# Kernel optimization log

Hardware: AMD Instinct MI355X
Metric: run time of the kernel (lower is better)

The kernel has to match this reference:

```python
"""Hybrid bidirectional encoder trunk (Hymba-style parallel head groups).

Each layer applies a pre-RMSNorm mixing sub-layer and then a pre-RMSNorm channel sub-layer. In the mixing sub-layer, ONE combined input projection is split into:
  * 4 head groups of a chunked gMLP spatial-gating unit: u * (W_s v + b), with a full 128x128 position-mixing matrix per group inside each 128-token chunk;
  * 4 heads of multi-head latent attention: low-rank q / kv latents and a shared decoupled rotary key, over all positions in both directions.
The group outputs are RMS-normalised, concatenated and passed through ONE output projection. The channel sub-layer is a dense squared-ReLU MLP. The trunk ends with a final RMSNorm.

Inputs:  x_prompt (BATCH, SEQ, D_MODEL), x_sample (DEC_BATCH, DEC_SEQ, D_MODEL), plus weights stacked over DEPTH.
Outputs: (y_prompt (BATCH, SEQ, D_MODEL), y_sample (DEC_BATCH, DEC_SEQ, D_MODEL)).
"""
import jax, jax.numpy as jnp
from jax import lax

D_MODEL = 1024
BATCH = 8
SEQ = 4096
DEPTH = 1
DEC_BATCH = 32
DEC_SEQ = 2048

MIX_WIDTH = D_MODEL
A_WIDTH = MIX_WIDTH // 2
A_HEADS = 4
A_HEAD_DIM = A_WIDTH // A_HEADS
CHUNK = 128
B_HEADS = 4
NOPE_DIM = 128
ROPE_DIM = 64
V_DIM = 128
QK_DIM = NOPE_DIM + ROPE_DIM
B_WIDTH = B_HEADS * V_DIM
Q_RANK = 384
KV_RANK = 256
IN_COLS = 2 * A_WIDTH + Q_RANK + KV_RANK + ROPE_DIM
D_FF = 4 * D_MODEL
Q_BLOCK = 128
ROPE_BASE = 10000.0
EPS = 1e-6
ATTN_SCALE = QK_DIM ** -0.5


def rms_norm(x, g):
    xf = x.astype(jnp.float32)
    y = xf * lax.rsqrt(jnp.mean(xf * xf, axis=-1, keepdims=True) + EPS)
    return (y * g.astype(jnp.float32)).astype(x.dtype)


def rope_tables(seq):
    inv = 1.0 / (ROPE_BASE ** (jnp.arange(0, ROPE_DIM, 2, dtype=jnp.float32) / ROPE_DIM))
    ang = jnp.arange(seq, dtype=jnp.float32)[:, None] * inv[None, :]
    return jnp.cos(ang), jnp.sin(ang)


def apply_rope(x, cos, sin):
    x1, x2 = jnp.split(x.astype(jnp.float32), 2, axis=-1)
    c = cos[None, :, None, :]
    s = sin[None, :, None, :]
    return jnp.concatenate([x1 * c - x2 * s, x1 * s + x2 * c], axis=-1).astype(x.dtype)


def chunked_spatial_gating(u, v, sgu_norm, w_spatial, b_spatial):
    bsz, seq, _ = u.shape
    n_chunks = seq // CHUNK
    v = rms_norm(v.reshape(bsz, seq, A_HEADS, A_HEAD_DIM), sgu_norm.reshape(A_HEADS, A_HEAD_DIM))
    v = v.reshape(bsz, n_chunks, CHUNK, A_HEADS, A_HEAD_DIM)
    s = jnp.einsum('hpq,bcqhd->bcphd', w_spatial, v) + b_spatial.T[None, None, :, :, None]
    return u * s.reshape(bsz, seq, A_WIDTH)


def latent_attention(c_q, c_kv, k_rope, q_norm, w_uq, kv_norm, w_ukv, cos, sin):
    bsz, seq, _ = c_q.shape
    q = jnp.einsum('bsr,rn->bsn', rms_norm(c_q, q_norm), w_uq).reshape(bsz, seq, B_HEADS, QK_DIM)
    kv = jnp.einsum('bsr,rn->bsn', rms_norm(c_kv, kv_norm), w_ukv).reshape(bsz, seq, B_HEADS, NOPE_DIM + V_DIM)
    q_nope, q_pe = q[..., :NOPE_DIM], q[..., NOPE_DIM:]
    k_nope, v = kv[..., :NOPE_DIM], kv[..., NOPE_DIM:]
    q_pe = apply_rope(q_pe, cos, sin)
    k_pe = apply_rope(k_rope[:, :, None, :], cos, sin)
    q = jnp.concatenate([q_nope, q_pe], axis=-1) * ATTN_SCALE
    k = jnp.concatenate([k_nope, jnp.broadcast_to(k_pe, (bsz, seq, B_HEADS, ROPE_DIM))], axis=-1)
    q_blocks = q.reshape(bsz, seq // Q_BLOCK, Q_BLOCK, B_HEADS, QK_DIM).transpose(1, 0, 2, 3, 4)

    def attend(qb):
        sc = jnp.einsum('bqhd,bkhd->bhqk', qb, k).astype(jnp.float32)
        p = jax.nn.softmax(sc, axis=-1).astype(v.dtype)
        return jnp.einsum('bhqk,bkhd->bqhd', p, v)

    o = lax.map(attend, q_blocks)
    return o.transpose(1, 0, 2, 3, 4).reshape(bsz, seq, B_WIDTH)


def encoder_layer(x, norm_mix, w_in, sgu_norm, w_spatial, b_spatial, q_norm, w_uq, kv_norm, w_ukv,
                  out_norm_a, out_norm_b, w_out, norm_ffn, w_ff1, w_ff2, cos, sin):
    h = rms_norm(x, norm_mix)
    z = jnp.einsum('bsd,dn->bsn', h, w_in)
    uv = jax.nn.gelu(z[..., :2 * A_WIDTH])
    u, v = uv[..., :A_WIDTH], uv[..., A_WIDTH:]
    o = 2 * A_WIDTH
    c_q = z[..., o:o + Q_RANK]
    o = o + Q_RANK
    c_kv = z[..., o:o + KV_RANK]
    o = o + KV_RANK
    k_rope = z[..., o:o + ROPE_DIM]
    y_a = chunked_spatial_gating(u, v, sgu_norm, w_spatial, b_spatial)
    y_b = latent_attention(c_q, c_kv, k_rope, q_norm, w_uq, kv_norm, w_ukv, cos, sin)
    y = jnp.concatenate([rms_norm(y_a, out_norm_a), rms_norm(y_b, out_norm_b)], axis=-1)
    x = x + jnp.einsum('bsm,md->bsd', y, w_out)
    h = rms_norm(x, norm_ffn)
    f = jnp.square(jax.nn.relu(jnp.einsum('bsd,df->bsf', h, w_ff1)))
    return x + jnp.einsum('bsf,fd->bsd', f, w_ff2)


def run_trunk(x, norm_mix, w_in, sgu_norm, w_spatial, b_spatial, q_norm, w_uq, kv_norm, w_ukv,
              out_norm_a, out_norm_b, w_out, norm_ffn, w_ff1, w_ff2, norm_final):
    cos, sin = rope_tables(x.shape[1])
    for l in range(DEPTH):
        x = encoder_layer(x, norm_mix[l], w_in[l], sgu_norm[l], w_spatial[l], b_spatial[l],
                          q_norm[l], w_uq[l], kv_norm[l], w_ukv[l], out_norm_a[l], out_norm_b[l],
                          w_out[l], norm_ffn[l], w_ff1[l], w_ff2[l], cos, sin)
    return rms_norm(x, norm_final)


def setup_inputs(seed: int = 0) -> dict:
    key = jax.random.key(seed)
    ks = jax.random.split(key, 20)
    f32 = jnp.float32

    def nrm(k, shape, scale):
        return jax.random.normal(k, shape, dtype=f32) * scale

    def gain(k, shape):
        return 1.0 + 0.02 * jax.random.normal(k, shape, dtype=f32)

    L = DEPTH
    return {
        "x_prompt": jax.random.normal(ks[0], (BATCH, SEQ, D_MODEL), dtype=f32),
        "x_sample": jax.random.normal(ks[1], (DEC_BATCH, DEC_SEQ, D_MODEL), dtype=f32),
        "norm_mix": gain(ks[2], (L, D_MODEL)),
        "w_in": nrm(ks[3], (L, D_MODEL, IN_COLS), D_MODEL ** -0.5),
        "sgu_norm": gain(ks[4], (L, A_WIDTH)),
        "w_spatial": nrm(ks[5], (L, A_HEADS, CHUNK, CHUNK), CHUNK ** -0.5),
        "b_spatial": 1.0 + 0.1 * jax.random.normal(ks[6], (L, A_HEADS, CHUNK), dtype=f32),
        "q_norm": gain(ks[7], (L, Q_RANK)),
        "w_uq": nrm(ks[8], (L, Q_RANK, B_HEADS * QK_DIM), Q_RANK ** -0.5),
        "kv_norm": gain(ks[9], (L, KV_RANK)),
        "w_ukv": nrm(ks[10], (L, KV_RANK, B_HEADS * (NOPE_DIM + V_DIM)), KV_RANK ** -0.5),
        "out_norm_a": gain(ks[11], (L, A_WIDTH)),
        "out_norm_b": gain(ks[12], (L, B_WIDTH)),
        "w_out": nrm(ks[13], (L, MIX_WIDTH, D_MODEL), MIX_WIDTH ** -0.5),
        "norm_ffn": gain(ks[14], (L, D_MODEL)),
        "w_ff1": nrm(ks[15], (L, D_MODEL, D_FF), D_MODEL ** -0.5),
        "w_ff2": nrm(ks[16], (L, D_FF, D_MODEL), D_FF ** -0.5),
        "norm_final": gain(ks[17], (D_MODEL,)),
    }


def reference(x_prompt, x_sample, norm_mix, w_in, sgu_norm, w_spatial, b_spatial, q_norm, w_uq,
              kv_norm, w_ukv, out_norm_a, out_norm_b, w_out, norm_ffn, w_ff1, w_ff2, norm_final):
    y_prompt = run_trunk(x_prompt, norm_mix, w_in, sgu_norm, w_spatial, b_spatial, q_norm, w_uq,
                         kv_norm, w_ukv, out_norm_a, out_norm_b, w_out, norm_ffn, w_ff1, w_ff2, norm_final)
    y_sample = run_trunk(x_sample, norm_mix, w_in, sgu_norm, w_spatial, b_spatial, q_norm, w_uq,
                         kv_norm, w_ukv, out_norm_a, out_norm_b, w_out, norm_ffn, w_ff1, w_ff2, norm_final)
    return (y_prompt, y_sample)
```

## Files before the change

kernel.hip:

```cpp
#include <hip/hip_runtime.h>
#include <hip/hip_cooperative_groups.h>
#include <cstdio>
#include <cstdint>
namespace pg8 {
#define PG8_LAS __attribute__((address_space(3)))
typedef unsigned short bf16_t;
typedef short bf16x8 __attribute__((ext_vector_type(8)));
typedef float f32x4 __attribute__((ext_vector_type(4)));
typedef unsigned u32x4 __attribute__((ext_vector_type(4)));
constexpr int BM = 256, BK = 64, HALF = 128, HTB = HALF * BK * 2  , STAGE_BYTES = 8 * HTB, NXCD = 8, WGM = 8;

__host__ __device__ __forceinline__ int lds_byte(int r, int c) { const int st = (r >> 4) * 2 + (c >> 5), rr = r & 15, cc = c & 31, ob = rr * 64 + cc * 2; return st * 1024 + (ob ^ (((ob >> 9) & 1) << 5)); }
__host__ __device__ __forceinline__ void stage_rc(int b, int& R, int& C) { const int st = b / 1024, sb = b % 1024, swz = sb ^ (((sb >> 9) & 1) << 5); R = (st >> 1) * 16 + swz / 64; C = (st & 1) * 32 + (swz % 64) / 2; }
__host__ __device__ __forceinline__ int perm32(int rho) { const int n = rho >> 4, i = rho & 15; return 8 * (i >> 2) + 4 * n + (i & 3); }

struct Unit { int pm, pn; };
struct Gemm { const bf16_t* A; const bf16_t* Bt; int M, N, K, lda, ldb; };

struct StaticOrder {
    int nM, nN, nwg, G, c;
    __host__ __device__ void init(int M, int N, int G_, int c_) { nM = M / BM; nN = N / BM; nwg = nM * nN; G = G_; c = c_; }
    __host__ __device__ bool next(int i, Unit& u) const {
        const long L = (long)i * G + c; if (L >= nwg) return false;
        int wgid = (int)L; { const int q = nwg / NXCD, r = nwg % NXCD, xcd = wgid % NXCD, off = wgid / NXCD; wgid = (xcd < r ? xcd * (q + 1) : r * (q + 1) + (xcd - r) * q) + off; }
// ... 54 lines not shown
    __device__ __forceinline__ void operator()(const f32x4 (&acc)[2][2][4][2], const Unit& u, int wr, int wc, int fr, int fq) const {
        asm volatile("" : "+v"(fr), "+v"(fq));
        const int row0 = u.pm * BM + wr * 64 + fr; const float QS = 0.07216878364870322f * 1.4426950408889634f;
#pragma unroll
        for (int ai = 0; ai < 2; ++ai)
#pragma unroll
            for (int m = 0; m < 4; ++m) { const int row = row0 + ai * HALF + m * 16;
                float part = 0.f; if (fq < 3) part = sum4(*(const f32x4*)(stat1 + (size_t)row * 20 + 4 * fq));
                part = fq_sum(part); const float rs = __builtin_amdgcn_rsqf(part * (1.0f / 384.0f) + 1e-6f) * QS; const int pos = row_pos(row);
#pragma unroll
                for (int bj = 0; bj < 2; ++bj) { const int col8 = u.pn * BM + bj * HALF + wc * 32 + 8 * fq; const int d = col8 % 192;
                    f32x4 v0 = acc[ai][bj][m][0] * rs, v1 = acc[ai][bj][m][1] * rs;
                    { const bool pe = d >= 128; const int i0 = pe ? (d - 128) >> 1 : 0; f32x4 c = *(const f32x4*)(ropec + pos * 32 + i0), s = *(const f32x4*)(ropes + pos * 32 + i0);
                      if (!pe) { c = (f32x4){1.f, 1.f, 1.f, 1.f}; s = (f32x4){0.f, 0.f, 0.f, 0.f}; }
                      const f32x4 a = v0, b = v1;
                      v0[0] = a[0] * c[0] - a[1] * s[0]; v0[1] = a[0] * s[0] + a[1] * c[0]; v0[2] = a[2] * c[1] - a[3] * s[1]; v0[3] = a[2] * s[1] + a[3] * c[1];
                      v1[0] = b[0] * c[2] - b[1] * s[2]; v1[1] = b[0] * s[2] + b[1] * c[2]; v1[2] = b[2] * c[3] - b[3] * s[3]; v1[3] = b[2] * s[3] + b[3] * c[3]; }
                    *(u32x4*)(Q + (size_t)row * 768 + col8) = pack8(v0, v1); } }
    }
};
struct EpiKV {
    static constexpr bool PERM = true, AFTER_DRAIN = false;
    bf16_t* KF; bf16_t* VF; const float* stat1;
    __device__ __forceinline__ void operator()(const f32x4 (&acc)[2][2][4][2], const Unit& u, int wr, int wc, int fr, int fq) const {
        asm volatile("" : "+v"(fr), "+v"(fq));
        const int row0 = u.pm * BM + wr * 64 + fr;
#pragma unroll
        for (int ai = 0; ai < 2; ++ai)
#pragma unroll
            for (int m = 0; m < 4; ++m) { const int row = row0 + ai * HALF + m * 16;
                float part = 0.f; if (fq < 2) part = sum4(*(const f32x4*)(stat1 + (size_t)row * 20 + 12 + 4 * fq));
                part = fq_sum(part); const float rs = __builtin_amdgcn_rsqf(part * (1.0f / 256.0f) + 1e-6f);
#pragma unroll
                for (int bj = 0; bj < 2; ++bj) { const int cin = wc * 32 + 8 * fq;
                    const f32x4 v0 = acc[ai][bj][m][0] * rs, v1 = acc[ai][bj][m][1] * rs;
                    bf16_t* dst = (u.pn < 2) ? KF + (size_t)row * 768 + (2 * u.pn + bj) * 192 + cin : VF + (size_t)row * 512 + (2 * (u.pn - 2) + bj) * 128 + cin;
                    *(u32x4*)dst = pack8(v0, v1); } }
    }
};
struct EpiX1 {
    static constexpr bool PERM = true, AFTER_DRAIN = false;
    const float* xp; const float* xs; float* X1; bf16_t* XB; float* stat2;
    __device__ __forceinline__ void operator()(const f32x4 (&acc)[2][2][4][2], const Unit& u, int wr, int wc, int fr, int fq) const {
        asm volatile("" : "+v"(fr), "+v"(fq));
        const int row0 = u.pm * BM + wr * 64 + fr;
        const float* xb = (u.pm < 128) ? xp : xs; const size_t xsub = (u.pm < 128) ? 0 : (size_t)32768 * 1024;
#pragma unroll
        for (int ai = 0; ai < 2; ++ai)
#pragma unroll
            for (int m = 0; m < 4; ++m) { const int row = row0 + ai * HALF + m * 16; float ss = 0.f;
#pragma unroll
                for (int bj = 0; bj < 2; ++bj) { const size_t off = (size_t)row * 1024 + u.pn * BM + bj * HALF + wc * 32 + 8 * fq;
                    const f32x4 v0 = acc[ai][bj][m][0] + *(const f32x4*)(xb + (off - xsub)), v1 = acc[ai][bj][m][1] + *(const f32x4*)(xb + (off - xsub) + 4);
                    *(f32x4*)(X1 + off) = v0; *(f32x4*)(X1 + off + 4) = v1; *(u32x4*)(XB + off) = pack8(v0, v1); ss += sumsq8(v0, v1); }
                ss = fq_sum(ss); if (fq == 0) stat2[(size_t)row * 16 + u.pn * 4 + wc] = ss; }
    }
};
struct EpiF {
    static constexpr bool PERM = true, AFTER_DRAIN = false;
    bf16_t* F; const float* stat2;
    __device__ __forceinline__ void operator()(const f32x4 (&acc)[2][2][4][2], const Unit& u, int wr, int wc, int fr, int fq) const {
        asm volatile("" : "+v"(fr), "+v"(fq));
        const int row0 = u.pm * BM + wr * 64 + fr;
#pragma unroll
        for (int ai = 0; ai < 2; ++ai)
#pragma unroll
            for (int m = 0; m < 4; ++m) { const int row = row0 + ai * HALF + m * 16;
                const float part = fq_sum(sum4(*(const f32x4*)(stat2 + (size_t)row * 16 + 4 * fq))); const float rs = __builtin_amdgcn_rsqf(part * (1.0f / 1024.0f) + 1e-6f);
#pragma unroll
                for (int bj = 0; bj < 2; ++bj) { const size_t off = (size_t)row * 4096 + u.pn * BM + bj * HALF + wc * 32 + 8 * fq;
                    f32x4 v0 = acc[ai][bj][m][0] * rs, v1 = acc[ai][bj][m][1] * rs;
#pragma unroll
                    for (int e = 0; e < 4; ++e) { const float a = fmaxf(v0[e], 0.f), b = fmaxf(v1[e], 0.f); v0[e] = a * a; v1[e] = b * b; }
                    *(u32x4*)(F + off) = pack8(v0, v1); } }
    }
};
struct EpiX2 {
    static constexpr bool PERM = true, AFTER_DRAIN = false;
    float* X;
    __device__ __forceinline__ void operator()(const f32x4 (&acc)[2][2][4][2], const Unit& u, int wr, int wc, int fr, int fq) const {
        asm volatile("" : "+v"(fr), "+v"(fq));
        const int row0 = u.pm * BM + wr * 64 + fr;
#pragma unroll
        for (int ai = 0; ai < 2; ++ai)
#pragma unroll
            for (int m = 0; m < 4; ++m) { const int row = row0 + ai * HALF + m * 16;
#pragma unroll
                for (int bj = 0; bj < 2; ++bj) { const size_t off = (size_t)row * 1024 + u.pn * BM + bj * HALF + wc * 32 + 8 * fq;
                    const f32x4 v0 = acc[ai][bj][m][0] + *(const f32x4*)(X + off), v1 = acc[ai][bj][m][1] + *(const f32x4*)(X + off + 4);
                    *(f32x4*)(X + off) = v0; *(f32x4*)(X + off + 4) = v1; } }
    }
};
template <class Epi, class Sched, bool ALIGN_EPI = false, bool SP2 = false>
__device__ __forceinline__ void gemm_phase(PG8_LAS unsigned char* lds, const Gemm g, const Sched& S, const Epi& E) {
    int tid_ = threadIdx.x; asm volatile("" : "+v"(tid_));
    const int tid = tid_, wid = __builtin_amdgcn_readfirstlane(tid >> 6), lane = tid & 63, wr = wid >> 2, wc = wid & 3, fr = lane & 15, fq = lane >> 4;
    const int K = g.K, nt = K / BK;
    unsigned voffA[2], voffB[2];
#pragma unroll
    for (int i = 0; i < 2; ++i) { int R, C; stage_rc(tid * 16 + i * 8192, R, C); const int Rb = Epi::PERM ? ((R & ~31) + perm32(R & 31)) : R;
        voffA[i] = (unsigned)(R * g.lda + C) * 2u; voffB[i] = (unsigned)(Rb * g.ldb + C) * 2u; }
    const size_t kstep = (size_t)(BK * 2);
    const size_t hstepA = (size_t)HALF * g.lda * 2, hstepB = (size_t)HALF * g.ldb * 2;
    const size_t tstepA = 2 * hstepA, tstepB = 2 * hstepB;
    const unsigned ldsw = (unsigned)wid * 1024u;
    const int aoff = lds_byte(wr * 64 + fr, fq * 8), boff = lds_byte(wc * 32 + fr, fq * 8);
#define PG8_SA(b, h) (((b) * 2 + (h)) * HTB)
#define PG8_SB(b, h) ((4 + (b) * 2 + (h)) * HTB)
#define PG8_STAGE(bufoff, gbase, voff) do { _Pragma("unroll") for (int _i = 0; _i < 2; ++_i) \
        __builtin_amdgcn_global_load_lds((const unsigned*)((const char*)(gbase) + (voff)[_i]), (PG8_LAS unsigned*)(lds + (bufoff) + ldsw + _i * 8192), 16, 0, 0); } while (0)
#define PG8_LDA(dst, b, h) do { _Pragma("unroll") for (int m = 0; m < 4; ++m) _Pragma("unroll") for (int k = 0; k < 2; ++k) dst[m][k] = *(const PG8_LAS bf16x8*)(lds + PG8_SA(b, h) + aoff + m * 2048 + k * 1024); } while (0)
#define PG8_LDB(dst, b, h) do { _Pragma("unroll") for (int n = 0; n < 2; ++n) _Pragma("unroll") for (int k = 0; k < 2; ++k) dst[n][k] = *(const PG8_LAS bf16x8*)(lds + PG8_SB(b, h) + boff + n * 2048 + k * 1024); } while (0)
#define PG8_MMA(ai, bj, At, Bt) do { __builtin_amdgcn_s_setprio(1); _Pragma("unroll") for (int m = 0; m < 4; ++m) _Pragma("unroll") for (int n = 0; n < 2; ++n) _Pragma("unroll") for (int k = 0; k < 2; ++k) \
        acc[ai][bj][m][n] = __builtin_amdgcn_mfma_f32_16x16x32_bf16(Bt[n][k], At[m][k], acc[ai][bj][m][n], 0, 0, 0); __builtin_amdgcn_s_setprio(0); } while (0)
#define PG8_WAIT_V(n) asm volatile("s_waitcnt vmcnt(" #n ")" ::: "memory")
#define PG8_WAIT_L(n) asm volatile("s_waitcnt lgkmcnt(" #n ")" ::: "memory")
#define PG8_BAR __builtin_amdgcn_s_barrier()
#define PG8_SCHED __builtin_amdgcn_sched_barrier(0)
    Unit cur, nxt; int ui = 0;
    if (!S.next(0, cur)) return;
    f32x4 acc[2][2][4][2];
#pragma unroll
    for (int a = 0; a < 2; ++a)
#pragma unroll
        for (int b = 0; b < 2; ++b)
#pragma unroll
            for (int m = 0; m < 4; ++m)
#pragma unroll
                for (int n = 0; n < 2; ++n) acc[a][b][m][n] = (f32x4){0.f, 0.f, 0.f, 0.f};
    bf16x8 At[4][2], B0[2][2], B1[2][2];
    const char* cA = (const char*)g.A + (size_t)cur.pm * tstepA; const char* cB = (const char*)g.Bt + (size_t)cur.pn * tstepB;
    S.a_ready(cur);
    if constexpr (SP2) {
        PG8_STAGE(PG8_SB(0, 0), cB, voffB); PG8_STAGE(PG8_SB(0, 1), cB + hstepB, voffB); PG8_STAGE(PG8_SA(0, 0), cA, voffA); PG8_STAGE(PG8_SA(0, 1), cA + hstepA, voffA);
        if (wr == 1) PG8_BAR;
        PG8_WAIT_V(2); PG8_BAR;
        PG8_STAGE(PG8_SB(1, 0), cB + kstep, voffB); PG8_STAGE(PG8_SA(1, 0), cA + kstep, voffA); PG8_STAGE(PG8_SB(1, 1), cB + hstepB + kstep, voffB);
        PG8_WAIT_V(6); PG8_BAR;
    } else {
        PG8_STAGE(PG8_SB(0, 0), cB, voffB); PG8_STAGE(PG8_SA(0, 0), cA, voffA); PG8_STAGE(PG8_SB(0, 1), cB + hstepB, voffB); PG8_STAGE(PG8_SA(0, 1), cA + hstepA, voffA);
        if (wr == 1) PG8_BAR;
        PG8_WAIT_V(4); PG8_BAR;
        PG8_STAGE(PG8_SB(1, 0), cB + kstep, voffB); PG8_STAGE(PG8_SA(1, 0), cA + kstep, voffA); PG8_STAGE(PG8_SB(1, 1), cB + hstepB + kstep, voffB);
// ... 202 lines not shown
  if (hi == 0) li_l[r32] = l_reg; asm volatile("s_waitcnt lgkmcnt(0)" ::: "memory");
  bf16_t* stg = (bf16_t*)(lds + SHM_ATTN) + wid * 4096;
#pragma unroll
  for (int r = 0; r < 16; ++r) { const int orow = crow(r, hi); const float rl = __builtin_amdgcn_rcpf(li_l[orow]);
#pragma unroll
    for (int d0 = 0; d0 < 4; ++d0) stg[orow * 128 + d0 * 32 + r32] = (bf16_t)(cvtpk(o[d0][r] * rl, 0.f) & 0xffffu); }
  asm volatile("s_waitcnt lgkmcnt(0)" ::: "memory");
  int le = threadIdx.x & 63; asm volatile("" : "+v"(le));
  bf16_t* Yw = Yb + (long)(wid * QBLK + (le >> 4)) * LDY + (le & 15) * 8; float* sq_l = ws + 64;
#pragma unroll
  for (int i = 0; i < 8; ++i) { const u32x4 v = *(const u32x4*)(stg + (i * 4 + (le >> 4)) * 128 + (le & 15) * 8); float s = 0.f;
#pragma unroll
    for (int e = 0; e < 4; ++e) { const float a = __uint_as_float(v[e] << 16), b = __uint_as_float(v[e] & 0xffff0000u); s += a * a + b * b; }
    s += __shfl_xor(s, 1); s += __shfl_xor(s, 2); s += __shfl_xor(s, 4); s += __shfl_xor(s, 8);
    if ((le & 15) == 0) sq_l[i * 4 + (le >> 4)] += s;
    *(u32x4*)(Yw + (long)(i * 4) * LDY) = v; }
  __syncthreads();
#undef SLOAD
#undef SWRITE
#undef SWAIT
#undef RESC
}
__device__ __forceinline__ void attn_unit(const bf16_t* Q, const bf16_t* KF, const bf16_t* VF, bf16_t* Y, const float* gb, int rowbase, int q0, int seq, char* lds) {
  int tid_ = threadIdx.x; asm volatile("" : "+v"(tid_));
  const int tid = tid_, wid = __builtin_amdgcn_readfirstlane(tid >> 6); int lane = tid & 63;
  float* sq_l = (float*)(lds + 2 * SHM_V + 2 * SHM_K) + wid * 96 + 64;
  if (lane < 32) sq_l[lane] = 0.f;
#pragma unroll 1
  for (int h = 0; h < 4; ++h)
    attn_head(Q + (long)(rowbase + q0) * LDQ + h * DQK, KF + (long)rowbase * LDK + h * DQK, VF + (long)rowbase * LDV + h * DV, Y + (long)(rowbase + q0) * LDY + 512 + h * DV, seq, lds);
  asm volatile("" : "+v"(lane));
  float ssq[8];
#pragma unroll
  for (int i = 0; i < 8; ++i) ssq[i] = __builtin_amdgcn_rsqf(sq_l[i * 4 + (lane >> 4)] * (1.0f / 512.0f) + 1e-6f);
  bf16_t* Yw = Y + (long)(rowbase + q0 + wid * QBLK + (lane >> 4)) * LDY + 512 + (lane & 15) * 8;
#pragma unroll 1
  for (int h = 0; h < 4; ++h) { const float* gp = gb + h * 128 + (lane & 15) * 8; const pg8::f32x4 g0 = *(const pg8::f32x4*)gp, g1 = *(const pg8::f32x4*)(gp + 4);
#pragma unroll
    for (int i = 0; i < 8; ++i) { bf16_t* p = Yw + (long)(i * 4) * LDY + h * 128; const u32x4 v = *(const u32x4*)p; const float rs = ssq[i]; u32x4 w;
      w.x = cvtpk(__uint_as_float(v.x << 16) * rs * g0[0], __uint_as_float(v.x & 0xffff0000u) * rs * g0[1]); w.y = cvtpk(__uint_as_float(v.y << 16) * rs * g0[2], __uint_as_float(v.y & 0xffff0000u) * rs * g0[3]);
      w.z = cvtpk(__uint_as_float(v.z << 16) * rs * g1[0], __uint_as_float(v.z & 0xffff0000u) * rs * g1[1]); w.w = cvtpk(__uint_as_float(v.w << 16) * rs * g1[2], __uint_as_float(v.w & 0xffff0000u) * rs * g1[3]);
      *(u32x4*)p = w; } }
}
#undef KSWZ
#undef SBAR
#undef PKV
}

namespace sgu {
using att::bf16x8; using att::s16x4; using att::f32x16; using att::bf16_t;
typedef unsigned u32x2 __attribute__((ext_vector_type(2)));
__device__ __forceinline__ float bf2f(unsigned short b) { return __uint_as_float((unsigned)b << 16); }
#define SG_PK(L, H) (bf16x8){L[0], L[1], L[2], L[3], H[0], H[1], H[2], H[3]}
template <int KS, int J> __device__ __forceinline__ bf16x8 vfrag(int vbh) {
  const s16x4 l = att::tr_read<(KS >> 2) * 16384 + J * 512 + (KS & 3) * 4096>(vbh), h = att::tr_read<(KS >> 2) * 16384 + J * 512 + (KS & 3) * 4096 + 2048>(vbh);
  asm volatile("s_waitcnt lgkmcnt(0)" ::: "memory"); return SG_PK(l, h);
}
__device__ __forceinline__ void sgu_unit(const bf16_t* __restrict__ Z, const bf16_t* __restrict__ Ws, const float* __restrict__ bsp, const float* __restrict__ gsgu, const float* __restrict__ ga,
                                         bf16_t* __restrict__ Y, int chunk, char* lds) {
  int tid_ = threadIdx.x; asm volatile("" : "+v"(tid_));
  const int tid = tid_, wid = __builtin_amdgcn_readfirstlane(tid >> 6), lane = tid & 63, r32 = lane & 31, hi = lane >> 5;
  const long row0 = (long)chunk * 128;
#pragma unroll 1
  for (int it = 0; it < 4; ++it) {
    bf16x8 raw[4];
#pragma unroll
    for (int i = 0; i < 4; ++i) { const int idx = tid + 512 * (it * 4 + i), row = idx >> 6, g = idx & 63; raw[i] = *reinterpret_cast<const bf16x8*>(Z + (row0 + row) * 1792 + 512 + g * 8); }
#pragma unroll
    for (int i = 0; i < 4; ++i) { const int idx = tid + 512 * (it * 4 + i), row = idx >> 6, g = idx & 63;
      float f[8]; float ss = 0.f;
#pragma unroll
      for (int e = 0; e < 8; ++e) { f[e] = bf2f((unsigned short)raw[i][e]); ss += f[e] * f[e]; }
      ss += __shfl_xor(ss, 1); ss += __shfl_xor(ss, 2); ss += __shfl_xor(ss, 4); ss += __shfl_xor(ss, 8);
      const float rs = __builtin_amdgcn_rsqf(ss * (1.0f / 128.0f) + 1e-6f);
      const pg8::f32x4 g0 = *(const pg8::f32x4*)(gsgu + g * 8), g1 = *(const pg8::f32x4*)(gsgu + g * 8 + 4);
      pg8::f32x4 a = {f[0] * rs * g0[0], f[1] * rs * g0[1], f[2] * rs * g0[2], f[3] * rs * g0[3]}, b = {f[4] * rs * g1[0], f[5] * rs * g1[1], f[6] * rs * g1[2], f[7] * rs * g1[3]};
      const pg8::u32x4 w = pg8::pack8(a, b);
      *(pg8::u32x4*)(lds + ((g >> 4) * 2 + (row >> 6)) * 16384 + att::v_st(row & 63, (g & 15) * 8)) = w; }
  }
  __syncthreads();
  const int pb = wid >> 1, dsel = wid & 1;
  const int vb = (int)(uintptr_t)lds + att::v_rd_base(lane) + dsel * 1024;
  const long row = row0 + 32 * pb + r32;
  float yreg[4][2][16]; float ssq = 0.f;
#pragma unroll
  for (int h = 0; h < 4; ++h) {
    f32x16 acc0 = {}, acc1 = {};
    const bf16_t* wp = Ws + (long)(h * 128 + 32 * pb + r32) * 128 + 8 * hi;
    const int vbh = vb + h * 32768;
#define SG_STEP(KS) do { const bf16x8 wf = *reinterpret_cast<const bf16x8*>(wp + 16 * KS); const bf16x8 v0 = vfrag<KS, 0>(vbh), v1 = vfrag<KS, 1>(vbh); \
      acc0 = __builtin_amdgcn_mfma_f32_32x32x16_bf16(v0, wf, acc0, 0, 0, 0); acc1 = __builtin_amdgcn_mfma_f32_32x32x16_bf16(v1, wf, acc1, 0, 0, 0); } while (0)
    SG_STEP(0); SG_STEP(1); SG_STEP(2); SG_STEP(3); SG_STEP(4); SG_STEP(5); SG_STEP(6); SG_STEP(7);
#undef SG_STEP
    const float bb = bsp[h * 128 + 32 * pb + r32];
#pragma unroll
    for (int j = 0; j < 2; ++j)
#pragma unroll
      for (int rq = 0; rq < 4; ++rq) { const int d = 32 * (2 * dsel + j) + 8 * rq + 4 * hi;
        const u32x2 uu = *reinterpret_cast<const u32x2*>(Z + row * 1792 + h * 128 + d);
        const float u0 = __uint_as_float(uu.x << 16), u1 = __uint_as_float(uu.x & 0xffff0000u), u2 = __uint_as_float(uu.y << 16), u3 = __uint_as_float(uu.y & 0xffff0000u);
        const f32x16& ac = j ? acc1 : acc0;
        const float y0 = (ac[4 * rq + 0] + bb) * u0, y1 = (ac[4 * rq + 1] + bb) * u1, y2 = (ac[4 * rq + 2] + bb) * u2, y3 = (ac[4 * rq + 3] + bb) * u3;
        yreg[h][j][4 * rq + 0] = y0; yreg[h][j][4 * rq + 1] = y1; yreg[h][j][4 * rq + 2] = y2; yreg[h][j][4 * rq + 3] = y3;
        ssq += (y0 * y0 + y1 * y1) + (y2 * y2 + y3 * y3); }
  }
  ssq += __shfl_xor(ssq, 32);
  float* xs = (float*)(lds + 131072);
  if (hi == 0) xs[wid * 32 + r32] = ssq;
  __syncthreads();
  const float tot = xs[wid * 32 + r32] + xs[(wid ^ 1) * 32 + r32];
  const float rs = __builtin_amdgcn_rsqf(tot * (1.0f / 512.0f) + 1e-6f);
#pragma unroll
  for (int h = 0; h < 4; ++h)
#pragma unroll
    for (int j = 0; j < 2; ++j)
#pragma unroll
      for (int rq = 0; rq < 4; ++rq) { const int c = h * 128 + 32 * (2 * dsel + j) + 8 * rq + 4 * hi; const pg8::f32x4 gg = *(const pg8::f32x4*)(ga + c);
        u32x2 w; w.x = pg8::cvt_pk_bf16(yreg[h][j][4 * rq + 0] * rs * gg[0], yreg[h][j][4 * rq + 1] * rs * gg[1]); w.y = pg8::cvt_pk_bf16(yreg[h][j][4 * rq + 2] * rs * gg[2], yreg[h][j][4 * rq + 3] * rs * gg[3]);
        *reinterpret_cast<u32x2*>(Y + row * 1024 + c) = w; }
  __syncthreads();
}
#undef SG_PK
}

typedef unsigned short bf16;
typedef float f32x4 __attribute__((ext_vector_type(4)));
typedef unsigned v4u __attribute__((ext_vector_type(4)));
#define LAS __attribute__((address_space(3)))
constexpr int M_P = 8 * 4096, M_S = 32 * 2048, M = M_P + M_S;
constexpr int DM = 1024, NZ = 1792, FF = 4096;
constexpr size_t MiB = 1u << 20;
constexpr size_t WS_WIN = 1 * MiB, WS_WUQ = 5 * MiB, WS_WUKV = 6 * MiB, WS_WOUT = 7 * MiB, WS_W1 = 9 * MiB, WS_W2 = 17 * MiB, WS_WS = 25 * MiB, WS_ROPEC = 26 * MiB, WS_ROPES = 27 * MiB;
constexpr size_t WS_ST1 = 28 * MiB, WS_ST2 = 36 * MiB;
constexpr size_t WS_XN = 48 * MiB;
constexpr size_t WS_Z = 240 * MiB, WS_KF = 576 * MiB, WS_VF = 720 * MiB, WS_Y = 816 * MiB;
constexpr size_t WS_F = 240 * MiB, WS_END = 1008 * MiB;
constexpr int LDS_BYTES = att::SHM_ATTN + 65536 > 131072 + 4096 ? att::SHM_ATTN + 65536 : 131072 + 4096;
constexpr int NWAVES = 8;
constexpr int LDS_CTL_OFF = LDS_BYTES, LDS_TOTAL = LDS_BYTES + 64;
constexpr size_t WS_BAR = 0, BAR_ZERO_BYTES = 16384;

__device__ __forceinline__ unsigned f2bf(float f) { unsigned u = __builtin_bit_cast(unsigned, f); return (u + 0x7fffu + ((u >> 16) & 1u)) >> 16; }
__device__ __forceinline__ unsigned pk2(float lo, float hi) { return f2bf(lo) | (f2bf(hi) << 16); }
__device__ __forceinline__ float wave_sum(float v) {
#pragma unroll
    for (int o = 1; o < 64; o <<= 1) v += __shfl_xor(v, o);
    return v;
}
__device__ __forceinline__ int colmap(int mode, int nd) {
    if (mode == 1) { if (nd < 1664) return nd; if (nd < 1728) { const int j = nd - 1664; return 1664 + (j & 1) * 32 + (j >> 1); } return -1; }
    if (mode == 2) { const int h = nd / 192, d = nd % 192; if (d < 128) return nd; const int j = d - 128; return h * 192 + 128 + (j & 1) * 32 + (j >> 1); }
    if (mode == 3) { const int t = nd >> 9, hh = (nd >> 7) & 3, d = nd & 127; return hh * 256 + t * 128 + d; }
    return nd;
}
__device__ __forceinline__ void transpose_item(const float* W, int K, int N, int Npad, bf16* WT, const float* gain, int mode, LAS float* scr, int item, int lane) {
    const int nblk = Npad / 32, kb = item / nblk, nb = item % nblk, k0 = 64 * kb, n0 = 32 * nb;
    const int src = colmap(mode, n0 + (lane & 31));
#pragma unroll 8
    for (int i = 0; i < 32; ++i) { const int kk = 2 * i + (lane >> 5); float v = 0.f; if (src >= 0) { v = W[(size_t)(k0 + kk) * N + src]; if (gain) v *= gain[k0 + kk]; } scr[kk * 33 + (lane & 31)] = v; }
    asm volatile("s_waitcnt lgkmcnt(0)" ::: "memory");
    const int c = lane & 7;
#pragma unroll
    for (int j = 0; j < 4; ++j) { const int n = (lane >> 3) + 8 * j; const LAS float* s = scr + (8 * c) * 33 + n;
        v4u o; o.x = pk2(s[0 * 33], s[1 * 33]); o.y = pk2(s[2 * 33], s[3 * 33]); o.z = pk2(s[4 * 33], s[5 * 33]); o.w = pk2(s[6 * 33], s[7 * 33]);
        *(v4u*)(WT + (size_t)(n0 + n) * K + k0 + 8 * c) = o; }
    asm volatile("s_waitcnt lgkmcnt(0)" ::: "memory");
}
typedef __attribute__((address_space(1))) unsigned gu32;
#define XB_TMO      128
#define XB_XCNT(j)  (256  + 64 * (j))
#define XB_XSUB(j)  (1280 + 64 * (j))
// ... 75 lines not shown
    bf16* Win_t = (bf16*)(ws + WS_WIN); bf16* Wuq_t = (bf16*)(ws + WS_WUQ); bf16* Wukv_t = (bf16*)(ws + WS_WUKV); bf16* Wout_t = (bf16*)(ws + WS_WOUT);
    bf16* W1_t = (bf16*)(ws + WS_W1); bf16* W2_t = (bf16*)(ws + WS_W2); bf16* Wsb = (bf16*)(ws + WS_WS);
    float* ropec = (float*)(ws + WS_ROPEC); float* ropes = (float*)(ws + WS_ROPES); float* stat1 = (float*)(ws + WS_ST1); float* stat2 = (float*)(ws + WS_ST2);
    bf16* XN = (bf16*)(ws + WS_XN); bf16* Qb = XN; bf16* XB = XN;
    bf16* Z = (bf16*)(ws + WS_Z); bf16* KF = (bf16*)(ws + WS_KF); bf16* VF = (bf16*)(ws + WS_VF); bf16* Y = (bf16*)(ws + WS_Y); bf16* Fb = (bf16*)(ws + WS_F);
    const int lo = p.ph_lo, hi_ = p.ph_hi;
    volatile LAS unsigned* bst = (volatile LAS unsigned*)((LAS unsigned char*)lds + LDS_CTL_OFF);
    if (tid < 16) bst[tid] = 0u;
    __syncthreads();
    XcdBarrier bar; bar.bar = (unsigned*)(ws + WS_BAR); bar.x = 0; bar.st = bst;
    if (hi_ - lo > 1) bar = xcd_barrier_post((unsigned*)(ws + WS_BAR), bst);
#ifndef PHMASK
#define PHMASK 0xFF
#endif
#define IN(k) ((((PHMASK) >> (k)) & 1) && lo <= (k) && (k) < hi_)
#define SEAM(k) do { if (IN(k) && IN((k) + 1)) { if ((k) == 0) cg::this_grid().sync(); else xcd_barrier(bar); } } while (0)
    const int gw = vcu * NWAVES + wave, NGW = G * NWAVES;

    if (IN(0)) {
        LAS float* scr = (LAS float*)((LAS unsigned char*)lds + wave * 16384);
        constexpr int I_A = 16 * 56, I_B = 6 * 24, I_C = 4 * 32, I_D = 16 * 32, I_E = 16 * 128, I_F = 64 * 32;
        for (int it = gw; it < I_A + I_B + I_C + I_D + I_E + I_F; it += NGW) {
            int r = it;
            if (r < I_A) { transpose_item(p.in[I_WIN], 1024, 1728, 1792, Win_t, p.in[I_NMIX], 1, scr, r, lane); continue; } r -= I_A;
            if (r < I_B) { transpose_item(p.in[I_WUQ], 384, 768, 768, Wuq_t, p.in[I_QN], 2, scr, r, lane); continue; } r -= I_B;
            if (r < I_C) { transpose_item(p.in[I_WUKV], 256, 1024, 1024, Wukv_t, p.in[I_KVN], 3, scr, r, lane); continue; } r -= I_C;
            if (r < I_D) { transpose_item(p.in[I_WOUT], 1024, 1024, 1024, Wout_t, nullptr, 0, scr, r, lane); continue; } r -= I_D;
            if (r < I_E) { transpose_item(p.in[I_W1], 1024, 4096, 4096, W1_t, p.in[I_NFFN], 0, scr, r, lane); continue; } r -= I_E;
            transpose_item(p.in[I_W2], 4096, 1024, 1024, W2_t, nullptr, 0, scr, r, lane);
        }
        for (int i = bx * 512 + tid; i < 4 * 128 * 128 / 2; i += G * 512) { const float a = p.in[I_WSP][2 * i], b = p.in[I_WSP][2 * i + 1]; ((unsigned*)Wsb)[i] = pk2(a, b); }
        for (int i = bx * 512 + tid; i < 4096 * 32; i += G * 512) { const int pos = i >> 5, k = i & 31;
            const float inv = __builtin_amdgcn_exp2f(-(float)k * 0.41524101186092029f); const float ang = (float)pos * inv;
            const double t = (double)ang * 0.15915494309189535; const float fr = (float)(t - __builtin_floor(t));
            ropec[i] = __builtin_amdgcn_cosf(fr); ropes[i] = __builtin_amdgcn_sinf(fr); }
        for (int m = gw; m < M; m += NGW) {
            const float* xrow = (m < M_P) ? p.in[I_XP] + (size_t)m * DM : p.in[I_XS] + (size_t)(m - M_P) * DM;
            const f32x4* xr = (const f32x4*)xrow + lane; f32x4 v[4]; float s = 0.f;
#pragma unroll
            for (int j = 0; j < 4; ++j) { v[j] = xr[64 * j]; s += (v[j].x * v[j].x + v[j].y * v[j].y) + (v[j].z * v[j].z + v[j].w * v[j].w); }
            const float rstd = __builtin_amdgcn_rsqf(wave_sum(s) * (1.f / DM) + 1e-6f);
            unsigned long long* o8 = (unsigned long long*)(XN + (size_t)m * DM) + lane;
#pragma unroll
            for (int j = 0; j < 4; ++j) o8[64 * j] = (unsigned long long)pk2(v[j].x * rstd, v[j].y * rstd) | ((unsigned long long)pk2(v[j].z * rstd, v[j].w * rstd) << 32);
        }
    }
    SEAM(0);
    if (IN(1)) {
        pg8::Gemm g{XN, Win_t, M, NZ, DM, DM, DM}; pg8::StaticOrder S; S.init(M, NZ, G, bx);
        pg8::EpiZ E{Z, KF, stat1, ropec, ropes};
        pg8::gemm_phase<pg8::EpiZ, pg8::StaticOrder, true, true>((LAS unsigned char*)lds, g, S, E);
    }
    SEAM(1);
    if (IN(2)) {
#ifndef NO_GQ
        { pg8::Gemm g{Z + 1024, Wuq_t, M, 768, 384, NZ, 384}; pg8::StaticOrder S; S.init(M, 768, G, bx);
          pg8::EpiQ E{Qb, stat1, ropec, ropes};
          pg8::gemm_phase<pg8::EpiQ, pg8::StaticOrder, true, true>((LAS unsigned char*)lds, g, S, E); }
#endif
#ifndef NO_GKV
        { pg8::Gemm g{Z + 1408, Wukv_t, M, 1024, 256, NZ, 256}; pg8::StaticOrder S; S.init(M, 1024, G, bx);
          pg8::EpiKV E{KF, VF, stat1};
          pg8::gemm_phase<pg8::EpiKV, pg8::StaticOrder, true, true>((LAS unsigned char*)lds, g, S, E); }
#endif
        __syncthreads();
#ifndef NO_SGU
        for (int c = vcu; c < M / 128; c += G) sgu::sgu_unit(Z, Wsb, p.in[I_BSP], p.in[I_SGUN], p.in[I_ONA], Y, c, (char*)lds);
#endif
    }
    SEAM(2);
    if (IN(3)) {
        for (int it = 0;; ++it) {
            int u;
            if (G == 256) { if (vcu < 128) { if (it > 0) break; u = vcu; } else { if (it > 1) break; u = 128 + 2 * (vcu - 128) + it; } }
            else { u = bx + it * G; if (u >= 384) break; }
            const int s_ = u - 128;
            const int rowbase = (u < 128) ? (u >> 4) * 4096 : M_P + (s_ >> 3) * 2048, q0 = (u < 128) ? (u & 15) * 256 : (s_ & 7) * 256, seq = (u < 128) ? 4096 : 2048;
            att::attn_unit(Qb, KF, VF, Y, p.in[I_ONB], rowbase, q0, seq, (char*)lds);
        }
    }
    SEAM(3);
    if (IN(4)) {
        pg8::Gemm g{Y, Wout_t, M, DM, DM, DM, DM}; pg8::StaticOrder S; S.init(M, DM, G, bx);
        pg8::EpiX1 E{p.in[I_XP], p.in[I_XS], p.out, XB, stat2};
        pg8::gemm_phase<pg8::EpiX1, pg8::StaticOrder, true, true>((LAS unsigned char*)lds, g, S, E);
    }
    SEAM(4);
    if (IN(5)) {
        pg8::Gemm g{XB, W1_t, M, FF, DM, DM, DM}; pg8::StaticOrder S; S.init(M, FF, G, bx);
        pg8::EpiF E{Fb, stat2};
        pg8::gemm_phase<pg8::EpiF, pg8::StaticOrder, true, true>((LAS unsigned char*)lds, g, S, E);
    }
    SEAM(5);
    if (IN(6)) {
        pg8::Gemm g{Fb, W2_t, M, DM, FF, FF, FF}; pg8::StaticOrder S; S.init(M, DM, G, bx);
        pg8::EpiX2 E{p.out};
        pg8::gemm_phase<pg8::EpiX2, pg8::StaticOrder, true, true>((LAS unsigned char*)lds, g, S, E);
    }
    SEAM(6);
    if (IN(7)) {
        const f32x4* gf = (const f32x4*)p.in[I_NFIN] + lane;
        for (int m = gw; m < M; m += NGW) {
            f32x4* xr = (f32x4*)(p.out + (size_t)m * DM) + lane; f32x4 v[4]; float s = 0.f;
#pragma unroll
            for (int j = 0; j < 4; ++j) { v[j] = xr[64 * j]; s += (v[j].x * v[j].x + v[j].y * v[j].y) + (v[j].z * v[j].z + v[j].w * v[j].w); }
            const float rstd = __builtin_amdgcn_rsqf(wave_sum(s) * (1.f / DM) + 1e-6f);
#pragma unroll
            for (int j = 0; j < 4; ++j) xr[64 * j] = v[j] * rstd * gf[64 * j];
        }
    }
#undef IN
#undef SEAM
}

#ifndef MK_N_LAUNCHES
#define MK_N_LAUNCHES 1
#endif
extern "C" void kernel_launch(void* const* d_in, const int* in_sizes, int n_in, void* d_out, int out_size, void* d_ws, size_t ws_size, hipStream_t stream) {
    static int grid = 0;
    if (grid == 0) {
        if (n_in != 18 || in_sizes[0] != M_P * DM || in_sizes[1] != M_S * DM || out_size != M * DM || ws_size < WS_END) {
            fprintf(stderr, "kernel_launch: unexpected shapes (n_in %d, in0 %d, in1 %d, out %d, ws %zu); nothing launched\n", n_in, n_in > 0 ? in_sizes[0] : -1, n_in > 1 ? in_sizes[1] : -1, out_size, ws_size); grid = -1; return; }
        int dev = 0, cus = 0, per_cu = 0;
        if (hipGetDevice(&dev) != hipSuccess || hipDeviceGetAttribute(&cus, hipDeviceAttributeMultiprocessorCount, dev) != hipSuccess) { grid = -1; return; }
        if (hipFuncSetAttribute((const void*)mega_fwd, hipFuncAttributeMaxDynamicSharedMemorySize, LDS_TOTAL) != hipSuccess) { fprintf(stderr, "kernel_launch: hipFuncSetAttribute failed\n"); grid = -1; return; }
        if (hipOccupancyMaxActiveBlocksPerMultiprocessor(&per_cu, (const void*)mega_fwd, NWAVES * 64, LDS_TOTAL) != hipSuccess || per_cu < 1) { fprintf(stderr, "kernel_launch: occupancy query says %d\n", per_cu); per_cu = 1; }
        (void)hipGetLastError();
        grid = cus * per_cu;
    }
    if (grid < 0) return;
    if (hipMemsetAsync((char*)d_ws + WS_BAR, 0, BAR_ZERO_BYTES, stream) != hipSuccess) { fprintf(stderr, "kernel_launch: memset failed\n"); return; }
    Params a{};
    for (int i = 0; i < 18; ++i) a.in[i] = (const float*)d_in[i];
    a.out = (float*)d_out; a.ws = (unsigned char*)d_ws;
    if (MK_N_LAUNCHES == 1) {
        a.ph_lo = 0; a.ph_hi = 8;
        void* args[] = {&a};
        const hipError_t e = hipLaunchCooperativeKernel((const void*)mega_fwd, dim3(grid), dim3(NWAVES * 64), args, LDS_TOTAL, stream);
        if (e != hipSuccess) fprintf(stderr, "kernel_launch: cooperative launch failed: %s (grid %d)\n", hipGetErrorString(e), grid);
    } else {
        for (int ph = 0; ph < 8; ++ph) { a.ph_lo = ph; a.ph_hi = ph + 1; hipLaunchKernelGGL(mega_fwd, dim3(grid), dim3(NWAVES * 64), LDS_TOTAL, stream, a); }
    }
}
```

Measured before the change: 3.693 ms.

## Drop fp32 residual store, reuse bf16 residual, restructure SGU loads and LDS reads

The X1 epilogue no longer writes the fp32 residual and keeps only the bf16 copy. The final FFN epilogue reconstructs the residual from that bf16 copy, which removes an fp32 write and read per element but rounds the residual stream to bf16. The SGU unit now issues all 16 row loads per wave up front and hoists the gain loads out of the loop. It also batches the transposed LDS reads before the MFMAs, preloads the u and weight fragments, and stores intermediate y values as packed bf16, which adds a second rounding. Debug repeat macros (REP2/REP3) default to 1.

```diff
diff --git a/kernel.hip b/kernel.hip
--- a/kernel.hip
+++ b/kernel.hip
@@ -130,7 +130,7 @@
 #pragma unroll
                 for (int bj = 0; bj < 2; ++bj) { const size_t off = (size_t)row * 1024 + u.pn * BM + bj * HALF + wc * 32 + 8 * fq;
                     const f32x4 v0 = acc[ai][bj][m][0] + *(const f32x4*)(xb + (off - xsub)), v1 = acc[ai][bj][m][1] + *(const f32x4*)(xb + (off - xsub) + 4);
-                    *(f32x4*)(X1 + off) = v0; *(f32x4*)(X1 + off + 4) = v1; *(u32x4*)(XB + off) = pack8(v0, v1); ss += sumsq8(v0, v1); }
+                    *(u32x4*)(XB + off) = pack8(v0, v1); ss += sumsq8(v0, v1); }
                 ss = fq_sum(ss); if (fq == 0) stat2[(size_t)row * 16 + u.pn * 4 + wc] = ss; }
     }
 };
@@ -155,7 +155,7 @@
 };
 struct EpiX2 {
     static constexpr bool PERM = true, AFTER_DRAIN = false;
-    float* X;
+    float* X; const bf16_t* XB;
     __device__ __forceinline__ void operator()(const f32x4 (&acc)[2][2][4][2], const Unit& u, int wr, int wc, int fr, int fq) const {
         asm volatile("" : "+v"(fr), "+v"(fq));
         const int row0 = u.pm * BM + wr * 64 + fr;
@@ -165,8 +165,10 @@
             for (int m = 0; m < 4; ++m) { const int row = row0 + ai * HALF + m * 16;
 #pragma unroll
                 for (int bj = 0; bj < 2; ++bj) { const size_t off = (size_t)row * 1024 + u.pn * BM + bj * HALF + wc * 32 + 8 * fq;
-                    const f32x4 v0 = acc[ai][bj][m][0] + *(const f32x4*)(X + off), v1 = acc[ai][bj][m][1] + *(const f32x4*)(X + off + 4);
-                    *(f32x4*)(X + off) = v0; *(f32x4*)(X + off + 4) = v1; } }
+                    const u32x4 xb = *(const u32x4*)(XB + off);
+                    const f32x4 r0 = {__uint_as_float(xb.x << 16), __uint_as_float(xb.x & 0xffff0000u), __uint_as_float(xb.y << 16), __uint_as_float(xb.y & 0xffff0000u)};
+                    const f32x4 r1 = {__uint_as_float(xb.z << 16), __uint_as_float(xb.z & 0xffff0000u), __uint_as_float(xb.w << 16), __uint_as_float(xb.w & 0xffff0000u)};
+                    *(f32x4*)(X + off) = acc[ai][bj][m][0] + r0; *(f32x4*)(X + off + 4) = acc[ai][bj][m][1] + r1; } }
     }
 };
 template <class Epi, class Sched, bool ALIGN_EPI = false, bool SP2 = false>
@@ -475,56 +477,71 @@
 typedef unsigned u32x2 __attribute__((ext_vector_type(2)));
 __device__ __forceinline__ float bf2f(unsigned short b) { return __uint_as_float((unsigned)b << 16); }
 #define SG_PK(L, H) (bf16x8){L[0], L[1], L[2], L[3], H[0], H[1], H[2], H[3]}
-template <int KS, int J> __device__ __forceinline__ bf16x8 vfrag(int vbh) {
-  const s16x4 l = att::tr_read<(KS >> 2) * 16384 + J * 512 + (KS & 3) * 4096>(vbh), h = att::tr_read<(KS >> 2) * 16384 + J * 512 + (KS & 3) * 4096 + 2048>(vbh);
-  asm volatile("s_waitcnt lgkmcnt(0)" ::: "memory"); return SG_PK(l, h);
+template <int KS, int J> __device__ __forceinline__ void vread(int vbh, s16x4& l, s16x4& h) {
+  l = att::tr_read<(KS >> 2) * 16384 + J * 512 + (KS & 3) * 4096>(vbh); h = att::tr_read<(KS >> 2) * 16384 + J * 512 + (KS & 3) * 4096 + 2048>(vbh);
 }
 __device__ __forceinline__ void sgu_unit(const bf16_t* __restrict__ Z, const bf16_t* __restrict__ Ws, const float* __restrict__ bsp, const float* __restrict__ gsgu, const float* __restrict__ ga,
                                          bf16_t* __restrict__ Y, int chunk, char* lds) {
   int tid_ = threadIdx.x; asm volatile("" : "+v"(tid_));
   const int tid = tid_, wid = __builtin_amdgcn_readfirstlane(tid >> 6), lane = tid & 63, r32 = lane & 31, hi = lane >> 5;
   const long row0 = (long)chunk * 128;
-#pragma unroll 1
-  for (int it = 0; it < 4; ++it) {
-    bf16x8 raw[4];
-#pragma unroll
-    for (int i = 0; i < 4; ++i) { const int idx = tid + 512 * (it * 4 + i), row = idx >> 6, g = idx & 63; raw[i] = *reinterpret_cast<const bf16x8*>(Z + (row0 + row) * 1792 + 512 + g * 8); }
-#pragma unroll
-    for (int i = 0; i < 4; ++i) { const int idx = tid + 512 * (it * 4 + i), row = idx >> 6, g = idx & 63;
+  {
+    bf16x8 raw[16];
+    const bf16_t* zp = Z + (row0 + wid) * 1792 + 512 + lane * 8;
+#pragma unroll
+    for (int i = 0; i < 16; ++i) raw[i] = *reinterpret_cast<const bf16x8*>(zp + (long)(8 * i) * 1792);
+    const pg8::f32x4 g0 = *(const pg8::f32x4*)(gsgu + lane * 8), g1 = *(const pg8::f32x4*)(gsgu + lane * 8 + 4);
+    char* ldst = lds + (lane >> 4) * 32768;
+#pragma unroll
+    for (int i = 0; i < 16; ++i) { const int row = wid + 8 * i;
       float f[8]; float ss = 0.f;
 #pragma unroll
       for (int e = 0; e < 8; ++e) { f[e] = bf2f((unsigned short)raw[i][e]); ss += f[e] * f[e]; }
       ss += __shfl_xor(ss, 1); ss += __shfl_xor(ss, 2); ss += __shfl_xor(ss, 4); ss += __shfl_xor(ss, 8);
       const float rs = __builtin_amdgcn_rsqf(ss * (1.0f / 128.0f) + 1e-6f);
-      const pg8::f32x4 g0 = *(const pg8::f32x4*)(gsgu + g * 8), g1 = *(const pg8::f32x4*)(gsgu + g * 8 + 4);
       pg8::f32x4 a = {f[0] * rs * g0[0], f[1] * rs * g0[1], f[2] * rs * g0[2], f[3] * rs * g0[3]}, b = {f[4] * rs * g1[0], f[5] * rs * g1[1], f[6] * rs * g1[2], f[7] * rs * g1[3]};
-      const pg8::u32x4 w = pg8::pack8(a, b);
-      *(pg8::u32x4*)(lds + ((g >> 4) * 2 + (row >> 6)) * 16384 + att::v_st(row & 63, (g & 15) * 8)) = w; }
+      *(pg8::u32x4*)(ldst + (row >> 6) * 16384 + att::v_st(row & 63, (lane & 15) * 8)) = pg8::pack8(a, b); }
   }
   __syncthreads();
   const int pb = wid >> 1, dsel = wid & 1;
   const int vb = (int)(uintptr_t)lds + att::v_rd_base(lane) + dsel * 1024;
   const long row = row0 + 32 * pb + r32;
-  float yreg[4][2][16]; float ssq = 0.f;
+  unsigned ypk[4][2][8]; float ssq = 0.f;
 #pragma unroll
   for (int h = 0; h < 4; ++h) {
+    u32x2 uu[2][4];
+#pragma unroll
+    for (int j = 0; j < 2; ++j)
+#pragma unroll
+      for (int rq = 0; rq < 4; ++rq) uu[j][rq] = *reinterpret_cast<const u32x2*>(Z + row * 1792 + h * 128 + 32 * (2 * dsel + j) + 8 * rq + 4 * hi);
+    const float bb = bsp[h * 128 + 32 * pb + r32];
+    const bf16_t* wp = Ws + (long)(h * 128 + 32 * pb + r32) * 128 + 8 * hi;
+    bf16x8 wf[8];
+#pragma unroll
+    for (int ks = 0; ks < 8; ++ks) wf[ks] = *reinterpret_cast<const bf16x8*>(wp + 16 * ks);
     f32x16 acc0 = {}, acc1 = {};
-    const bf16_t* wp = Ws + (long)(h * 128 + 32 * pb + r32) * 128 + 8 * hi;
     const int vbh = vb + h * 32768;
-#define SG_STEP(KS) do { const bf16x8 wf = *reinterpret_cast<const bf16x8*>(wp + 16 * KS); const bf16x8 v0 = vfrag<KS, 0>(vbh), v1 = vfrag<KS, 1>(vbh); \
-      acc0 = __builtin_amdgcn_mfma_f32_32x32x16_bf16(v0, wf, acc0, 0, 0, 0); acc1 = __builtin_amdgcn_mfma_f32_32x32x16_bf16(v1, wf, acc1, 0, 0, 0); } while (0)
-    SG_STEP(0); SG_STEP(1); SG_STEP(2); SG_STEP(3); SG_STEP(4); SG_STEP(5); SG_STEP(6); SG_STEP(7);
-#undef SG_STEP
-    const float bb = bsp[h * 128 + 32 * pb + r32];
+    { s16x4 l[8], hh[8];
+      vread<0, 0>(vbh, l[0], hh[0]); vread<0, 1>(vbh, l[1], hh[1]); vread<1, 0>(vbh, l[2], hh[2]); vread<1, 1>(vbh, l[3], hh[3]);
+      vread<2, 0>(vbh, l[4], hh[4]); vread<2, 1>(vbh, l[5], hh[5]); vread<3, 0>(vbh, l[6], hh[6]); vread<3, 1>(vbh, l[7], hh[7]);
+      asm volatile("s_waitcnt lgkmcnt(0)" ::: "memory"); __builtin_amdgcn_sched_barrier(0);
+#pragma unroll
+      for (int ks = 0; ks < 4; ++ks) { acc0 = __builtin_amdgcn_mfma_f32_32x32x16_bf16(SG_PK(l[2 * ks], hh[2 * ks]), wf[ks], acc0, 0, 0, 0); acc1 = __builtin_amdgcn_mfma_f32_32x32x16_bf16(SG_PK(l[2 * ks + 1], hh[2 * ks + 1]), wf[ks], acc1, 0, 0, 0); } }
+    { s16x4 l[8], hh[8];
+      vread<4, 0>(vbh, l[0], hh[0]); vread<4, 1>(vbh, l[1], hh[1]); vread<5, 0>(vbh, l[2], hh[2]); vread<5, 1>(vbh, l[3], hh[3]);
+      vread<6, 0>(vbh, l[4], hh[4]); vread<6, 1>(vbh, l[5], hh[5]); vread<7, 0>(vbh, l[6], hh[6]); vread<7, 1>(vbh, l[7], hh[7]);
+      asm volatile("s_waitcnt lgkmcnt(0)" ::: "memory"); __builtin_amdgcn_sched_barrier(0);
+#pragma unroll
+      for (int ks = 0; ks < 4; ++ks) { acc0 = __builtin_amdgcn_mfma_f32_32x32x16_bf16(SG_PK(l[2 * ks], hh[2 * ks]), wf[4 + ks], acc0, 0, 0, 0); acc1 = __builtin_amdgcn_mfma_f32_32x32x16_bf16(SG_PK(l[2 * ks + 1], hh[2 * ks + 1]), wf[4 + ks], acc1, 0, 0, 0); } }
 #pragma unroll
     for (int j = 0; j < 2; ++j)
 #pragma unroll
-      for (int rq = 0; rq < 4; ++rq) { const int d = 32 * (2 * dsel + j) + 8 * rq + 4 * hi;
-        const u32x2 uu = *reinterpret_cast<const u32x2*>(Z + row * 1792 + h * 128 + d);
-        const float u0 = __uint_as_float(uu.x << 16), u1 = __uint_as_float(uu.x & 0xffff0000u), u2 = __uint_as_float(uu.y << 16), u3 = __uint_as_float(uu.y & 0xffff0000u);
+      for (int rq = 0; rq < 4; ++rq) {
+        const u32x2 u2 = uu[j][rq];
+        const float u0 = __uint_as_float(u2.x << 16), u1 = __uint_as_float(u2.x & 0xffff0000u), u2f = __uint_as_float(u2.y << 16), u3 = __uint_as_float(u2.y & 0xffff0000u);
         const f32x16& ac = j ? acc1 : acc0;
-        const float y0 = (ac[4 * rq + 0] + bb) * u0, y1 = (ac[4 * rq + 1] + bb) * u1, y2 = (ac[4 * rq + 2] + bb) * u2, y3 = (ac[4 * rq + 3] + bb) * u3;
-        yreg[h][j][4 * rq + 0] = y0; yreg[h][j][4 * rq + 1] = y1; yreg[h][j][4 * rq + 2] = y2; yreg[h][j][4 * rq + 3] = y3;
+        const float y0 = (ac[4 * rq + 0] + bb) * u0, y1 = (ac[4 * rq + 1] + bb) * u1, y2 = (ac[4 * rq + 2] + bb) * u2f, y3 = (ac[4 * rq + 3] + bb) * u3;
+        ypk[h][j][2 * rq] = pg8::cvt_pk_bf16(y0, y1); ypk[h][j][2 * rq + 1] = pg8::cvt_pk_bf16(y2, y3);
         ssq += (y0 * y0 + y1 * y1) + (y2 * y2 + y3 * y3); }
   }
   ssq += __shfl_xor(ssq, 32);
@@ -539,7 +556,8 @@
     for (int j = 0; j < 2; ++j)
 #pragma unroll
       for (int rq = 0; rq < 4; ++rq) { const int c = h * 128 + 32 * (2 * dsel + j) + 8 * rq + 4 * hi; const pg8::f32x4 gg = *(const pg8::f32x4*)(ga + c);
-        u32x2 w; w.x = pg8::cvt_pk_bf16(yreg[h][j][4 * rq + 0] * rs * gg[0], yreg[h][j][4 * rq + 1] * rs * gg[1]); w.y = pg8::cvt_pk_bf16(yreg[h][j][4 * rq + 2] * rs * gg[2], yreg[h][j][4 * rq + 3] * rs * gg[3]);
+        const unsigned p0 = ypk[h][j][2 * rq], p1 = ypk[h][j][2 * rq + 1];
+        u32x2 w; w.x = pg8::cvt_pk_bf16(__uint_as_float(p0 << 16) * rs * gg[0], __uint_as_float(p0 & 0xffff0000u) * rs * gg[1]); w.y = pg8::cvt_pk_bf16(__uint_as_float(p1 << 16) * rs * gg[2], __uint_as_float(p1 & 0xffff0000u) * rs * gg[3]);
         *reinterpret_cast<u32x2*>(Y + row * 1024 + c) = w; }
   __syncthreads();
 }
@@ -721,7 +739,10 @@
         pg8::gemm_phase<pg8::EpiZ, pg8::StaticOrder, true, true>((LAS unsigned char*)lds, g, S, E);
     }
     SEAM(1);
-    if (IN(2)) {
+#ifndef REP2
+#define REP2 1
+#endif
+    if (IN(2)) for (int rep_ = 0; rep_ < REP2; ++rep_) {
 #ifndef NO_GQ
         { pg8::Gemm g{Z + 1024, Wuq_t, M, 768, 384, NZ, 384}; pg8::StaticOrder S; S.init(M, 768, G, bx);
           pg8::EpiQ E{Qb, stat1, ropec, ropes};
@@ -738,7 +759,10 @@
 #endif
     }
     SEAM(2);
-    if (IN(3)) {
+#ifndef REP3
+#define REP3 1
+#endif
+    if (IN(3)) for (int rep_ = 0; rep_ < REP3; ++rep_) {
         for (int it = 0;; ++it) {
             int u;
             if (G == 256) { if (vcu < 128) { if (it > 0) break; u = vcu; } else { if (it > 1) break; u = 128 + 2 * (vcu - 128) + it; } }
@@ -763,7 +787,7 @@
     SEAM(5);
     if (IN(6)) {
         pg8::Gemm g{Fb, W2_t, M, DM, FF, FF, FF}; pg8::StaticOrder S; S.init(M, DM, G, bx);
-        pg8::EpiX2 E{p.out};
+        pg8::EpiX2 E{p.out, XB};
         pg8::gemm_phase<pg8::EpiX2, pg8::StaticOrder, true, true>((LAS unsigned char*)lds, g, S, E);
     }
     SEAM(6);
```

Measured after the change: 3.547 ms. 3.9% less time.
